# Performance work log

Hardware: AMD Instinct MI355X
Metric: run time of the kernel (lower is better)

Reference implementation:

```python
"""One layer of a bidirectional hybrid encoder trunk (macaron + parallel gated token mixers).

Inputs:
  x          (BATCH, SEQ, D_MODEL) float32 residual stream
  positions  (BATCH, SEQ) int32 absolute token positions (rotary phase)
  parameters stacked with a leading DEPTH axis (final_norm is (D_MODEL,)).
Output:
  (BATCH, SEQ, D_MODEL) float32

Per layer:
  h = h + 1/2 * SwiGLU(RMSNorm(h))                          # macaron half-step FFN (pre)
  n = RMSNorm(h); z = n @ W_in                               # one combined input projection
     z -> [c_q | c_kv | k_rope | u_ssm | gate_attn | gate_ssm]
  attn = MLA(c_q, c_kv, k_rope)  (bidirectional, rotary on decoupled dims)
  ssm  = GLU(GELU(S5_fwd(u) + S5_bwd(u) + D*u))               # bidirectional complex-diagonal SSM
  h = h + (sig(gate_attn)*attn@W_oa + sig(gate_ssm)*ssm@W_os) @ W_out
  h = h + 1/2 * SwiGLU(RMSNorm(h))                          # macaron half-step FFN (post)
out = RMSNorm(h)
"""
import math
import jax, jax.numpy as jnp
from jax import lax

D_MODEL = 1024
BATCH = 8
SEQ = 8192
DEPTH = 1

MLA_HEADS = 8
Q_LORA_RANK = 256
KV_LORA_RANK = 128
QK_NOPE_DIM = 64
QK_ROPE_DIM = 32
V_HEAD_DIM = 64
ROPE_THETA = 10000.0
Q_BLOCK = 128
SSM_GROUP = 16
SSM_GROUPS = 32
SSM_WIDTH = SSM_GROUP * SSM_GROUPS
SSM_STATE = 64
DT_MIN = 0.001
DT_MAX = 0.1
D_FF = 2816
FFN_RES = 0.5
EPS = 1e-6
MAX_POS_OFFSET = 4096

OFF_CQ = 0
OFF_CKV = OFF_CQ + Q_LORA_RANK
OFF_KR = OFF_CKV + KV_LORA_RANK
OFF_U = OFF_KR + QK_ROPE_DIM
OFF_GA = OFF_U + SSM_WIDTH
OFF_GS = OFF_GA + D_MODEL
IN_PROJ = OFF_GS + D_MODEL


def _rmsnorm(x, g):
    x32 = x.astype(jnp.float32)
    y = x32 * lax.rsqrt(jnp.mean(x32 * x32, axis=-1, keepdims=True) + EPS)
    return (y * g.astype(jnp.float32)).astype(x.dtype)


def _swiglu(x, w_gate, w_up, w_down):
    return (jax.nn.silu(x @ w_gate) * (x @ w_up)) @ w_down


def _rope_tables(positions):
    inv_freq = ROPE_THETA ** (-jnp.arange(0, QK_ROPE_DIM, 2, dtype=jnp.float32) / QK_ROPE_DIM)
    ang = positions.astype(jnp.float32)[..., None] * inv_freq
    return jnp.cos(ang), jnp.sin(ang)


def _apply_rope(t, cos, sin):
    half = t.shape[-1] // 2
    cos = cos.astype(t.dtype)
    sin = sin.astype(t.dtype)
    t1, t2 = t[..., :half], t[..., half:]
    return jnp.concatenate([t1 * cos - t2 * sin, t2 * cos + t1 * sin], axis=-1)


def _mla_attention(q_nope, q_rope, k_nope, k_rope, v):
    """Bidirectional MLA attention swept over 128-query blocks.
    q_nope (B,S,H,dn), q_rope (B,S,H,dr), k_nope (B,S,H,dn), k_rope (B,S,dr) shared, v (B,S,H,dv)."""
    b, s, h, _ = q_nope.shape
    dv = v.shape[-1]
    n_blk = s // Q_BLOCK
    scale = (QK_NOPE_DIM + QK_ROPE_DIM) ** -0.5

    def blocks(t):
        return t.reshape((b, n_blk, Q_BLOCK) + t.shape[2:]).swapaxes(0, 1)

    def attend(qs):
        qn, qr = qs
        sc = (jnp.einsum('bqhd,bkhd->bhqk', qn, k_nope)
              + jnp.einsum('bqhr,bkr->bhqk', qr, k_rope))
        p = jax.nn.softmax(sc.astype(jnp.float32) * scale, axis=-1).astype(v.dtype)
        return jnp.einsum('bhqk,bkhd->bqhd', p, v)

    o = lax.map(attend, (blocks(q_nope), blocks(q_rope)))
    return o.swapaxes(0, 1).reshape(b, s, h * dv)


def _ssm_direction(u, lam_re, lam_im, log_dt, b_re, b_im, c_re, c_im, reverse):
    """One direction of the grouped S5 layer, float32.
    u (S,B,G,I) real; lam (G,P); log_dt (G,); b (G,P,I); c (G,I,P). Returns Re(C h) (S,B,G,I)."""
    dt = jnp.exp(log_dt)[:, None]
    mag = jnp.exp(lam_re * dt)
    lb_re = mag * jnp.cos(lam_im * dt)
    lb_im = mag * jnp.sin(lam_im * dt)
    den = lam_re * lam_re + lam_im * lam_im
    nr = lb_re - 1.0
    k_re = (nr * lam_re + lb_im * lam_im) / den
    k_im = (lb_im * lam_re - nr * lam_im) / den
    bb_re = k_re[..., None] * b_re - k_im[..., None] * b_im
    bb_im = k_re[..., None] * b_im + k_im[..., None] * b_re
    x_re = jnp.einsum('sbgi,gpi->sbgp', u, bb_re)
    x_im = jnp.einsum('sbgi,gpi->sbgp', u, bb_im)
    seq = u.shape[0]
    a_re = jnp.broadcast_to(lb_re, (seq, 1) + lb_re.shape)
    a_im = jnp.broadcast_to(lb_im, (seq, 1) + lb_im.shape)

    def combine(e1, e2):
        ar1, ai1, xr1, xi1 = e1
        ar2, ai2, xr2, xi2 = e2
        ar = ar2 * ar1 - ai2 * ai1
        ai = ar2 * ai1 + ai2 * ar1
        xr = ar2 * xr1 - ai2 * xi1 + xr2
        xi = ar2 * xi1 + ai2 * xr1 + xi2
        return (ar, ai, xr, xi)

    _, _, h_re, h_im = lax.associative_scan(combine, (a_re, a_im, x_re, x_im),
                                            reverse=reverse, axis=0)
    return (jnp.einsum('sbgp,gip->sbgi', h_re, c_re)
            - jnp.einsum('sbgp,gip->sbgi', h_im, c_im))


def setup_inputs(seed: int = 0) -> dict:
    key = jax.random.key(seed)
    ks = iter(jax.random.split(key, 48))
    f32 = jnp.float32

    def nrm(shape, fan_in):
        return jax.random.normal(next(ks), shape, f32) * (fan_in ** -0.5)

    def gain(shape):
        return 1.0 + 0.02 * jax.random.normal(next(ks), shape, f32)

    L, D, G, P, I = DEPTH, D_MODEL, SSM_GROUPS, SSM_STATE, SSM_GROUP
    x = jax.random.normal(next(ks), (BATCH, SEQ, D), f32)
    offset = jax.random.randint(next(ks), (BATCH, 1), 0, MAX_POS_OFFSET, dtype=jnp.int32)
    positions = (jnp.arange(SEQ, dtype=jnp.int32)[None, :] + offset).astype(jnp.int32)

    n_idx = jnp.arange(P, dtype=f32)
    lam_re = -0.5 + 0.01 * jax.random.normal(next(ks), (L, 2, G, P), f32)
    lam_im = jnp.pi * n_idx + 0.01 * jax.random.normal(next(ks), (L, 2, G, P), f32)
    log_dt = jax.random.uniform(next(ks), (L, 2, G), f32,
                                minval=math.log(DT_MIN), maxval=math.log(DT_MAX))

    return {
        "x": x,
        "positions": positions,
        "ffn1_norm": gain((L, D)),
        "ffn1_w_gate": nrm((L, D, D_FF), D),
        "ffn1_w_up": nrm((L, D, D_FF), D),
        "ffn1_w_down": nrm((L, D_FF, D), D_FF),
        "mix_norm": gain((L, D)),
        "w_in": nrm((L, D, IN_PROJ), D),
        "q_norm": gain((L, Q_LORA_RANK)),
        "w_uq": nrm((L, Q_LORA_RANK, MLA_HEADS * (QK_NOPE_DIM + QK_ROPE_DIM)), Q_LORA_RANK),
        "kv_norm": gain((L, KV_LORA_RANK)),
        "w_ukv": nrm((L, KV_LORA_RANK, MLA_HEADS * (QK_NOPE_DIM + V_HEAD_DIM)), KV_LORA_RANK),
        "w_o_attn": nrm((L, MLA_HEADS * V_HEAD_DIM, D), MLA_HEADS * V_HEAD_DIM),
        "ssm_lambda_re": lam_re,
        "ssm_lambda_im": lam_im,
        "ssm_log_dt": log_dt,
        "ssm_b_re": nrm((L, 2, G, P, I), 2 * I),
        "ssm_b_im": nrm((L, 2, G, P, I), 2 * I),
        "ssm_c_re": nrm((L, 2, G, I, P), 2 * P),
        "ssm_c_im": nrm((L, 2, G, I, P), 2 * P),
        "ssm_d": jax.random.normal(next(ks), (L, SSM_WIDTH), f32),
        "w_glu": nrm((L, SSM_WIDTH, 2 * SSM_WIDTH), SSM_WIDTH),
        "b_glu": 0.01 * jax.random.normal(next(ks), (L, 2 * SSM_WIDTH), f32),
        "w_o_ssm": nrm((L, SSM_WIDTH, D), SSM_WIDTH),
        "w_out": nrm((L, D, D), D),
        "ffn2_norm": gain((L, D)),
        "ffn2_w_gate": nrm((L, D, D_FF), D),
        "ffn2_w_up": nrm((L, D, D_FF), D),
        "ffn2_w_down": nrm((L, D_FF, D), D_FF),
        "final_norm": gain((D,)),
    }


def reference(x, positions, ffn1_norm, ffn1_w_gate, ffn1_w_up, ffn1_w_down, mix_norm, w_in,
              q_norm, w_uq, kv_norm, w_ukv, w_o_attn, ssm_lambda_re, ssm_lambda_im,
              ssm_log_dt, ssm_b_re, ssm_b_im, ssm_c_re, ssm_c_im, ssm_d, w_glu, b_glu,
              w_o_ssm, w_out, ffn2_norm, ffn2_w_gate, ffn2_w_up, ffn2_w_down, final_norm):
    b, s, _ = x.shape
    f32 = jnp.float32
    cos, sin = _rope_tables(positions)
    h = x
    for l in range(DEPTH):
        h = h + FFN_RES * _swiglu(_rmsnorm(h, ffn1_norm[l]), ffn1_w_gate[l], ffn1_w_up[l], ffn1_w_down[l])

        n = _rmsnorm(h, mix_norm[l])
        z = n @ w_in[l]
        c_q = z[..., OFF_CQ:OFF_CKV]
        c_kv = z[..., OFF_CKV:OFF_KR]
        k_r = z[..., OFF_KR:OFF_U]
        u = z[..., OFF_U:OFF_GA]
        g_attn = z[..., OFF_GA:OFF_GS]
        g_ssm = z[..., OFF_GS:IN_PROJ]

        q = (_rmsnorm(c_q, q_norm[l]) @ w_uq[l]).reshape(b, s, MLA_HEADS, QK_NOPE_DIM + QK_ROPE_DIM)
        q_nope = q[..., :QK_NOPE_DIM]
        q_rope = _apply_rope(q[..., QK_NOPE_DIM:], cos[:, :, None, :], sin[:, :, None, :])
        kv = (_rmsnorm(c_kv, kv_norm[l]) @ w_ukv[l]).reshape(b, s, MLA_HEADS, QK_NOPE_DIM + V_HEAD_DIM)
        k_nope = kv[..., :QK_NOPE_DIM]
        v = kv[..., QK_NOPE_DIM:]
        k_rope = _apply_rope(k_r, cos, sin)
        attn = _mla_attention(q_nope, q_rope, k_nope, k_rope, v)

        u32 = u.astype(f32)
        ug = u32.reshape(b, s, SSM_GROUPS, SSM_GROUP).swapaxes(0, 1)
        y_dirs = []
        for direction, rev in ((0, False), (1, True)):
            y_dirs.append(_ssm_direction(
                ug,
                ssm_lambda_re[l, direction].astype(f32), ssm_lambda_im[l, direction].astype(f32),
                ssm_log_dt[l, direction].astype(f32),
                ssm_b_re[l, direction].astype(f32), ssm_b_im[l, direction].astype(f32),
                ssm_c_re[l, direction].astype(f32), ssm_c_im[l, direction].astype(f32),
                rev))
        y_ssm = (y_dirs[0] + y_dirs[1]).swapaxes(0, 1).reshape(b, s, SSM_WIDTH)
        y_ssm = (y_ssm + ssm_d[l].astype(f32) * u32).astype(x.dtype)
        glu = jax.nn.gelu(y_ssm) @ w_glu[l] + b_glu[l]
        ssm_out = glu[..., :SSM_WIDTH] * jax.nn.sigmoid(glu[..., SSM_WIDTH:])

        merged = (jax.nn.sigmoid(g_attn) * (attn @ w_o_attn[l])
                  + jax.nn.sigmoid(g_ssm) * (ssm_out @ w_o_ssm[l]))
        h = h + merged @ w_out[l]

        h = h + FFN_RES * _swiglu(_rmsnorm(h, ffn2_norm[l]), ffn2_w_gate[l], ffn2_w_up[l], ffn2_w_down[l])
    return _rmsnorm(h, final_norm)
```

## Files before the change

kernel.hip:

```cpp
#include <hip/hip_runtime.h>
#include <hip/hip_cooperative_groups.h>
#include <cstdio>
#include <cstdint>
namespace cg = cooperative_groups;

#define LAS __attribute__((address_space(3)))
#define DI __device__ __forceinline__
typedef unsigned short bf16_t;
typedef short bf16x8 __attribute__((ext_vector_type(8)));
typedef short s16x4 __attribute__((ext_vector_type(4)));
typedef float f32x2 __attribute__((ext_vector_type(2)));
typedef float f32x4 __attribute__((ext_vector_type(4)));
typedef float f32x16 __attribute__((ext_vector_type(16)));
typedef unsigned u32x2 __attribute__((ext_vector_type(2)));
typedef unsigned u32x4 __attribute__((ext_vector_type(4)));
typedef __bf16 bf16x2_t __attribute__((ext_vector_type(2)));

constexpr int NB = 8, SEQ = 8192, T = NB * SEQ, D = 1024, FF = 2816, NH = 8;
constexpr int NIN = 3072;
constexpr int CL = 32, NCH = SEQ / CL;
constexpr int MG = T / CL;
constexpr int KP = 768;
constexpr float EPS = 1e-6f;
constexpr float QSCALE = 0.14724438f;

constexpr size_t MiB = 1u << 20, QM = MiB / 4;
constexpr size_t O_WGU1 = 0, O_WD1 = 11 * MiB, O_WGU2 = O_WD1 + 22 * QM, O_WD2 = O_WGU2 + 11 * MiB, O_WIN = O_WD2 + 22 * QM;
constexpr size_t O_WUQ = O_WIN + 6 * MiB, O_WUK = O_WUQ + 2 * QM, O_WUV = O_WUK + QM, O_WOA = O_WUV + QM, O_WGLU = O_WOA + MiB, O_WOS = O_WGLU + MiB, O_WOUT = O_WOS + MiB;
constexpr size_t O_WST = O_WOUT + 2 * MiB, O_WSS2 = O_WST + 8 * MiB, O_KT = O_WSS2 + 24 * MiB, O_AL = O_KT + 2 * MiB, O_SSQ = O_AL + QM;
constexpr size_t O_ROPE = O_SSQ + 6 * QM, O_HB = O_ROPE + 8 * MiB, O_H = O_HB + 128 * MiB, O_ACT = O_H + 256 * MiB, O_R4 = O_ACT + 352 * MiB;
constexpr size_t O_CQ = O_ACT, O_CKV = O_CQ + 32 * MiB, O_KR = O_CKV + 16 * MiB, O_APACK = O_KR + 4 * MiB, O_Q = O_APACK + 96 * MiB, O_KN = O_Q + 96 * MiB;
constexpr size_t O_MG = O_Q, O_MRG = O_HB;
constexpr size_t O_VT = O_R4, O_SLOC = O_VT + 64 * MiB, O_ATTN = O_SLOC + 64 * MiB, O_END = O_ATTN + 64 * MiB, O_GY = O_VT, O_SO = O_SLOC;
static_assert(O_KN + 64 * MiB <= O_R4, "act overlay");
constexpr size_t O_CTL = O_END, CTL_BYTES = 16384, WS_NEED = O_CTL + CTL_BYTES;
static_assert(WS_NEED <= 1024 * MiB, "workspace");
static_assert(O_WIN == 33 * MiB && O_ROPE % 256 == 0 && O_HB % 256 == 0, "map");

DI unsigned pk2(float lo, float hi) { f32x2 v = {lo, hi}; bf16x2_t b = __builtin_convertvector(v, bf16x2_t); return __builtin_bit_cast(unsigned, b); }
DI float bflo(unsigned u) { return __builtin_bit_cast(float, u << 16); }
DI float bfhi(unsigned u) { return __builtin_bit_cast(float, u & 0xffff0000u); }
DI float sigm(float x) { return __builtin_amdgcn_rcpf(1.0f + __expf(-x)); }
DI float silu(float x) { return x * sigm(x); }
DI float gelu_tanh(float x) { const float z = 1.5957691216f * (x + 0.044715f * x * x * x); return x * sigm(z); }
DI float wave_sum(float v) {
#pragma unroll
    for (int o = 1; o < 64; o <<= 1) v += __shfl_xor(v, o);
    return v;
}
DI int lane_id() { int l; asm volatile("v_mbcnt_lo_u32_b32 %0, -1, 0\n\tv_mbcnt_hi_u32_b32 %0, -1, %0" : "=v"(l)); return l; }
DI float max3f(float a, float b, float c) { return __builtin_fmaxf(__builtin_fmaxf(a, b), c); }
DI u32x4 pack8(f32x4 a, f32x4 b) { u32x4 w; w.x = pk2(a[0], a[1]); w.y = pk2(a[2], a[3]); w.z = pk2(b[0], b[1]); w.w = pk2(b[2], b[3]); return w; }

namespace pg8 {
constexpr int BM = 256, BK = 64, HALF = 128, HTB = HALF * BK * 2, STAGE_BYTES = 8 * HTB, NXCD = 8, WGM = 8;
DI int lds_byte(int r, int c) { const int st = (r >> 4) * 2 + (c >> 5), rr = r & 15, cc = c & 31, ob = rr * 64 + cc * 2; return st * 1024 + (ob ^ (((ob >> 9) & 1) << 5)); }
DI void stage_rc(int b, int& R, int& C) { const int st = b / 1024, sb = b % 1024, swz = sb ^ (((sb >> 9) & 1) << 5); R = (st >> 1) * 16 + swz / 64; C = (st & 1) * 32 + (swz % 64) / 2; }
DI int perm32(int rho) { const int n = rho >> 4, i = rho & 15; return 8 * (i >> 2) + 4 * n + (i & 3); }

struct Unit { int g, pm, pn; };
struct Gemm { const bf16_t* A; const bf16_t* Bt; int lda, ldb, K; size_t gsA, gsB; };
struct Order {
    int nM, nN, nwg, total, G, c;
    DI void init(int nM_, int nN_, int ngroups, int G_, int c_) { nM = nM_; nN = nN_; nwg = nM * nN; total = nwg * ngroups; G = G_; c = c_; }
    DI bool next(int i, Unit& u) const {
        const long L = (long)i * G + c; if (L >= total) return false;
        u.g = (int)(L / nwg); int wgid = (int)(L % nwg);
        { const int q = nwg / NXCD, r = nwg % NXCD, xcd = wgid % NXCD, off = wgid / NXCD; wgid = (xcd < r ? xcd * (q + 1) : r * (q + 1) + (xcd - r) * q) + off; }
        const int nig = WGM * nN, gid = wgid / nig, fm = gid * WGM, gsz = (nM - fm) < WGM ? (nM - fm) : WGM;
        u.pm = fm + ((wgid % nig) % gsz); u.pn = (wgid % nig) / gsz; return true;
    }
};

template <class Epi>
DI void gemm_phase(LAS unsigned char* lds, const int wid, const Gemm g, const Order& S, const Epi& E) {
    const int lane = lane_id(), tid = wid * 64 + lane, wr = wid >> 2, wc = wid & 3, fr = lane & 15, fq = lane >> 4;
    const int K = g.K, nt = K / BK;
    unsigned voffA[2], voffB[2];
#pragma unroll
    for (int i = 0; i < 2; ++i) { int R, C; stage_rc(tid * 16 + i * 8192, R, C); const int Rb = (R & ~31) + perm32(R & 31);
        voffA[i] = (unsigned)(R * g.lda + C) * 2u; voffB[i] = (unsigned)(Rb * g.ldb + C) * 2u; }
    const size_t kstep = (size_t)(BK * 2);
    const size_t hstepA = (size_t)HALF * g.lda * 2, hstepB = (size_t)HALF * g.ldb * 2;
    const unsigned ldsw = (unsigned)wid * 1024u;
    const int aoff = lds_byte(wr * 64 + fr, fq * 8), boff = lds_byte(wc * 32 + fr, fq * 8);
#define PG8_SA(b, h) (((b) * 2 + (h)) * HTB)
#define PG8_SB(b, h) ((4 + (b) * 2 + (h)) * HTB)
#define PG8_STAGE(bufoff, gbase, voff) do { _Pragma("unroll") for (int _i = 0; _i < 2; ++_i) \
        __builtin_amdgcn_global_load_lds((const unsigned*)((const char*)(gbase) + (voff)[_i]), (LAS unsigned*)(lds + (bufoff) + ldsw + _i * 8192), 16, 0, 0); } while (0)
#define PG8_LDA(dst, b, h) do { _Pragma("unroll") for (int m = 0; m < 4; ++m) _Pragma("unroll") for (int k = 0; k < 2; ++k) dst[m][k] = *(const LAS bf16x8*)(lds + PG8_SA(b, h) + aoff + m * 2048 + k * 1024); } while (0)
#define PG8_LDB(dst, b, h) do { _Pragma("unroll") for (int n = 0; n < 2; ++n) _Pragma("unroll") for (int k = 0; k < 2; ++k) dst[n][k] = *(const LAS bf16x8*)(lds + PG8_SB(b, h) + boff + n * 2048 + k * 1024); } while (0)
#define PG8_MMA(ai, bj, At, Bt) do { __builtin_amdgcn_s_setprio(1); _Pragma("unroll") for (int m = 0; m < 4; ++m) _Pragma("unroll") for (int n = 0; n < 2; ++n) _Pragma("unroll") for (int k = 0; k < 2; ++k) \
        acc[ai][bj][m][n] = __builtin_amdgcn_mfma_f32_16x16x32_bf16(Bt[n][k], At[m][k], acc[ai][bj][m][n], 0, 0, 0); __builtin_amdgcn_s_setprio(0); } while (0)
#define PG8_WAIT_V(n) asm volatile("s_waitcnt vmcnt(" #n ")" ::: "memory")
#define PG8_WAIT_L(n) asm volatile("s_waitcnt lgkmcnt(" #n ")" ::: "memory")
#define PG8_BAR __builtin_amdgcn_s_barrier()
#define PG8_SCHED __builtin_amdgcn_sched_barrier(0)
    Unit cur, nxt; int ui = 0;
    if (!S.next(0, cur)) return;
    f32x4 acc[2][2][4][2];
#pragma unroll
    for (int a = 0; a < 2; ++a)
#pragma unroll
        for (int b = 0; b < 2; ++b)
#pragma unroll
            for (int m = 0; m < 4; ++m)
#pragma unroll
                for (int n = 0; n < 2; ++n) acc[a][b][m][n] = (f32x4){0.f, 0.f, 0.f, 0.f};
    bf16x8 At[4][2], B0[2][2], B1[2][2];
    const char* cA = (const char*)(g.A + (size_t)cur.g * g.gsA + (size_t)cur.pm * BM * g.lda);
    const char* cB = (const char*)(g.Bt + (size_t)cur.g * g.gsB + (size_t)cur.pn * BM * g.ldb);
    PG8_STAGE(PG8_SB(0, 0), cB, voffB); PG8_STAGE(PG8_SB(0, 1), cB + hstepB, voffB); PG8_STAGE(PG8_SA(0, 0), cA, voffA); PG8_STAGE(PG8_SA(0, 1), cA + hstepA, voffA);
    if (wr == 1) PG8_BAR;
    PG8_WAIT_V(2); PG8_BAR;
    PG8_STAGE(PG8_SB(1, 0), cB + kstep, voffB); PG8_STAGE(PG8_SA(1, 0), cA + kstep, voffA); PG8_STAGE(PG8_SB(1, 1), cB + hstepB + kstep, voffB);
    PG8_WAIT_V(6); PG8_BAR;
    for (;;) {
        const bool has_next = S.next(ui + 1, nxt);
        const char* nA = has_next ? (const char*)(g.A + (size_t)nxt.g * g.gsA + (size_t)nxt.pm * BM * g.lda) : cA;
        const char* nB = has_next ? (const char*)(g.Bt + (size_t)nxt.g * g.gsB + (size_t)nxt.pn * BM * g.ldb) : cB;
        for (int t = 0; t < nt; t += 2) {
            const bool last = (t == nt - 2);
            const char* a1 = cA + (size_t)(t + 1) * kstep;
            const char* a2 = last ? nA : cA + (size_t)(t + 2) * kstep; const char* b2 = last ? nB : cB + (size_t)(t + 2) * kstep;
            const char* a3 = a2 + kstep; const char* b3 = b2 + kstep;
            PG8_LDB(B0, 0, 0); PG8_LDB(B1, 0, 1); PG8_SCHED; PG8_LDA(At, 0, 0); PG8_STAGE(PG8_SA(1, 1), a1 + hstepA, voffA);
            PG8_WAIT_V(8); PG8_WAIT_L(0); PG8_BAR; PG8_MMA(0, 0, At, B0); PG8_MMA(0, 1, At, B1); PG8_BAR; PG8_SCHED;
            PG8_LDA(At, 0, 1); PG8_STAGE(PG8_SB(0, 0), b2, voffB); PG8_STAGE(PG8_SB(0, 1), b2 + hstepB, voffB); PG8_STAGE(PG8_SA(0, 0), a2, voffA);
            PG8_WAIT_V(8); PG8_WAIT_L(0); PG8_BAR; PG8_MMA(1, 0, At, B0); PG8_MMA(1, 1, At, B1); PG8_BAR; PG8_SCHED;
            PG8_LDB(B0, 1, 0); PG8_LDB(B1, 1, 1); PG8_SCHED; PG8_LDA(At, 1, 0); PG8_STAGE(PG8_SA(0, 1), a2 + hstepA, voffA);
            PG8_WAIT_V(8); PG8_WAIT_L(0); PG8_BAR; PG8_MMA(0, 0, At, B0); PG8_MMA(0, 1, At, B1); PG8_BAR; PG8_SCHED;
            PG8_LDA(At, 1, 1); PG8_STAGE(PG8_SB(1, 0), b3, voffB); PG8_STAGE(PG8_SB(1, 1), b3 + hstepB, voffB); PG8_STAGE(PG8_SA(1, 0), a3, voffA);
            PG8_WAIT_V(8); PG8_WAIT_L(0); PG8_BAR; PG8_MMA(1, 0, At, B0); PG8_MMA(1, 1, At, B1); PG8_BAR; PG8_SCHED;
        }
        if (wr == 0) PG8_BAR;
        E(acc, cur, wr, wc, fr, fq);
        if (!has_next) break;
#pragma unroll
        for (int a = 0; a < 2; ++a)
#pragma unroll
            for (int b = 0; b < 2; ++b)
#pragma unroll
                for (int m = 0; m < 4; ++m)
#pragma unroll
                    for (int n = 0; n < 2; ++n) acc[a][b][m][n] = (f32x4){0.f, 0.f, 0.f, 0.f};
        cur = nxt; cA = nA; cB = nB; ++ui;
        if (wr == 1) PG8_BAR;
    }
    PG8_WAIT_V(0);
    PG8_BAR;
#undef PG8_SA
#undef PG8_SB
#undef PG8_STAGE
#undef PG8_LDA
#undef PG8_LDB
#undef PG8_MMA
#undef PG8_WAIT_V
#undef PG8_WAIT_L
#undef PG8_BAR
#undef PG8_SCHED
}
}
using pg8::Unit;
typedef f32x4 Acc[2][2][4][2];

#define EPI_ROWS(ai, m) _Pragma("unroll") for (int ai = 0; ai < 2; ++ai) _Pragma("unroll") for (int m = 0; m < 4; ++m)
DI int epi_row(const Unit& u, int ai, int wr, int m, int fr) { return u.pm * 256 + ai * 128 + wr * 64 + m * 16 + fr; }
DI int epi_col(const Unit& u, int bj, int wc, int fq) { return u.pn * 256 + bj * 128 + wc * 32 + 8 * fq; }
DI float rstd_of(float ssq, float invn) { return __builtin_amdgcn_rsqf(ssq * invn + EPS); }

struct EpiSwiglu {
    const float* ssq; bf16_t* act;
    DI void operator()(const Acc& acc, const Unit& u, int wr, int wc, int fr, int fq) const {
        const int cb = u.pn * 128 + wc * 32 + 8 * fq;
        EPI_ROWS(ai, m) { const int row = epi_row(u, ai, wr, m, fr); const float r = rstd_of(ssq[row], 1.0f / D);
            f32x4 v[2];
#pragma unroll
            for (int n = 0; n < 2; ++n)
#pragma unroll
                for (int j = 0; j < 4; ++j) v[n][j] = silu(acc[ai][0][m][n][j] * r) * (acc[ai][1][m][n][j] * r);
            *(u32x4*)(act + (size_t)row * FF + cb) = pack8(v[0], v[1]); }
    }
};
struct EpiResid {
    const float* res; float* out; float alpha; bf16_t* ob; float* ssq;
    DI void operator()(const Acc& acc, const Unit& u, int wr, int wc, int fr, int fq) const {
        EPI_ROWS(ai, m) { const int row = epi_row(u, ai, wr, m, fr); float sq = 0.f;
#pragma unroll
            for (int bj = 0; bj < 2; ++bj) { const size_t off = (size_t)row * D + epi_col(u, bj, wc, fq);
                const f32x4 r0 = *(const f32x4*)(res + off), r1 = *(const f32x4*)(res + off + 4);
                const f32x4 o0 = r0 + alpha * acc[ai][bj][m][0], o1 = r1 + alpha * acc[ai][bj][m][1];
                *(f32x4*)(out + off) = o0; *(f32x4*)(out + off + 4) = o1;
                if (ob) *(u32x4*)(ob + off) = pack8(o0, o1);
                sq += (o0[0] * o0[0] + o0[1] * o0[1]) + (o0[2] * o0[2] + o0[3] * o0[3]) + (o1[0] * o1[0] + o1[1] * o1[1]) + (o1[2] * o1[2] + o1[3] * o1[3]); }
            sq += __shfl_xor(sq, 16); sq += __shfl_xor(sq, 32);
            if (fq == 0) unsafeAtomicAdd(ssq + row, sq); }
    }
};
struct EpiWin {
    float* ssq1; const f32x2* rope; unsigned char* ws; bf16_t* sga;
    DI void operator()(const Acc& acc, const Unit& u, int wr, int wc, int fr, int fq) const {
        const int pn = u.pn;
        const float* ssq2 = ssq1 + T; float* ssqq = ssq1 + 2 * T; float* ssqkv = ssq1 + 3 * T;
        bf16_t* cq = (bf16_t*)(ws + O_CQ); bf16_t* ckv = (bf16_t*)(ws + O_CKV); bf16_t* kr = (bf16_t*)(ws + O_KR); bf16_t* apack = (bf16_t*)(ws + O_APACK); bf16_t* sgs = sga + (size_t)T * D;
        EPI_ROWS(ai, m) { const int row = epi_row(u, ai, wr, m, fr); const float r = rstd_of(ssq2[row], 1.0f / D);
            if (pn == 0) { float sq = 0.f;
#pragma unroll
                for (int bj = 0; bj < 2; ++bj) { const f32x4 a = acc[ai][bj][m][0] * r, b = acc[ai][bj][m][1] * r;
                    *(u32x4*)(cq + (size_t)row * 256 + bj * 128 + wc * 32 + 8 * fq) = pack8(a, b);
                    sq += (a[0] * a[0] + a[1] * a[1]) + (a[2] * a[2] + a[3] * a[3]) + (b[0] * b[0] + b[1] * b[1]) + (b[2] * b[2] + b[3] * b[3]); }
                sq += __shfl_xor(sq, 16); sq += __shfl_xor(sq, 32);
                if (fq == 0) unsafeAtomicAdd(ssqq + row, sq);
            } else if (pn == 1) {
                { const f32x4 a = acc[ai][0][m][0] * r, b = acc[ai][0][m][1] * r;
                  *(u32x4*)(ckv + (size_t)row * 128 + wc * 32 + 8 * fq) = pack8(a, b);
                  float sq = (a[0] * a[0] + a[1] * a[1]) + (a[2] * a[2] + a[3] * a[3]) + (b[0] * b[0] + b[1] * b[1]) + (b[2] * b[2] + b[3] * b[3]);
                  sq += __shfl_xor(sq, 16); sq += __shfl_xor(sq, 32);
                  if (fq == 0) unsafeAtomicAdd(ssqkv + row, sq); }
                if (wc == 0) {
                    const f32x4 a = acc[ai][1][m][0] * r, b = acc[ai][1][m][1] * r;
                    const f32x4 c0 = *(const f32x4*)(rope + (size_t)row * 16 + 4 * fq), c1 = *(const f32x4*)(rope + (size_t)row * 16 + 4 * fq + 2);
                    f32x4 oa, ob;
                    oa[0] = a[0] * c0[0] - a[1] * c0[1]; oa[1] = a[1] * c0[0] + a[0] * c0[1]; oa[2] = a[2] * c0[2] - a[3] * c0[3]; oa[3] = a[3] * c0[2] + a[2] * c0[3];
                    ob[0] = b[0] * c1[0] - b[1] * c1[1]; ob[1] = b[1] * c1[0] + b[0] * c1[1]; ob[2] = b[2] * c1[2] - b[3] * c1[3]; ob[3] = b[3] * c1[2] + b[2] * c1[3];
                    *(u32x4*)(kr + (size_t)row * 32 + 8 * fq) = pack8(oa, ob); }
            } else if (pn < 4) {
#pragma unroll
                for (int bj = 0; bj < 2; ++bj) { const int uc = (pn - 2) * 256 + bj * 128 + wc * 32 + 8 * fq; const int gg = uc >> 4, i0 = uc & 15;
                    *(u32x4*)(apack + ((size_t)gg * MG + (row >> 5)) * KP + (row & 31) * 16 + i0) = pack8(acc[ai][bj][m][0] * r, acc[ai][bj][m][1] * r); }
            } else { bf16_t* dst = pn < 8 ? sga : sgs; const int c0 = ((pn - 4) & 3) * 256;
#pragma unroll
                for (int bj = 0; bj < 2; ++bj) { f32x4 a, b;
#pragma unroll
                    for (int j = 0; j < 4; ++j) { a[j] = sigm(acc[ai][bj][m][0][j] * r); b[j] = sigm(acc[ai][bj][m][1][j] * r); }
                    *(u32x4*)(dst + (size_t)row * D + c0 + bj * 128 + wc * 32 + 8 * fq) = pack8(a, b); }
            } }
    }
};
struct EpiQ {
    const float* ssqq; const f32x2* rope; bf16_t* q;
    DI void operator()(const Acc& acc, const Unit& u, int wr, int wc, int fr, int fq) const {
        EPI_ROWS(ai, m) { const int row = epi_row(u, ai, wr, m, fr); const float r = rstd_of(ssqq[row], 1.0f / 256) * QSCALE;
#pragma unroll
            for (int bj = 0; bj < 2; ++bj) { const int c = epi_col(u, bj, wc, fq); const int d = c % 96;
                f32x4 a = acc[ai][bj][m][0] * r, b = acc[ai][bj][m][1] * r;
                if (d >= 64) { const int i0 = (d - 64) >> 1;
                    const f32x4 c0 = *(const f32x4*)(rope + (size_t)row * 16 + i0), c1 = *(const f32x4*)(rope + (size_t)row * 16 + i0 + 2);
                    f32x4 oa, ob;
                    oa[0] = a[0] * c0[0] - a[1] * c0[1]; oa[1] = a[1] * c0[0] + a[0] * c0[1]; oa[2] = a[2] * c0[2] - a[3] * c0[3]; oa[3] = a[3] * c0[2] + a[2] * c0[3];
                    ob[0] = b[0] * c1[0] - b[1] * c1[1]; ob[1] = b[1] * c1[0] + b[0] * c1[1]; ob[2] = b[2] * c1[2] - b[3] * c1[3]; ob[3] = b[3] * c1[2] + b[2] * c1[3];
                    a = oa; b = ob; }
                *(u32x4*)(q + (size_t)row * 768 + c) = pack8(a, b); } }
    }
};
struct EpiRowScale {
    const float* ssq; float invn; bf16_t* o; int ldo;
    DI void operator()(const Acc& acc, const Unit& u, int wr, int wc, int fr, int fq) const {
        EPI_ROWS(ai, m) { const int row = epi_row(u, ai, wr, m, fr); const float r = rstd_of(ssq[row], invn);
#pragma unroll
            for (int bj = 0; bj < 2; ++bj) *(u32x4*)(o + (size_t)row * ldo + epi_col(u, bj, wc, fq)) = pack8(acc[ai][bj][m][0] * r, acc[ai][bj][m][1] * r); }
    }
};
struct EpiVt {
    const float* ssq; bf16_t* vt;
    DI void operator()(const Acc& acc, const Unit& u, int wr, int wc, int fr, int fq) const {
#pragma unroll
        for (int bj = 0; bj < 2; ++bj) { const int c = epi_col(u, bj, wc, fq);
            const f32x4 s0 = *(const f32x4*)(ssq + c), s1 = *(const f32x4*)(ssq + c + 4); f32x4 r0, r1;
#pragma unroll
            for (int j = 0; j < 4; ++j) { r0[j] = rstd_of(s0[j], 1.0f / 128); r1[j] = rstd_of(s1[j], 1.0f / 128); }
            EPI_ROWS(ai, m) { const int row = epi_row(u, ai, wr, m, fr);
                *(u32x4*)(vt + (size_t)row * T + c) = pack8(acc[ai][bj][m][0] * r0, acc[ai][bj][m][1] * r1); } }
    }
};
struct EpiSloc {
    float* sloc;
    DI void operator()(const Acc& acc, const Unit& u, int wr, int wc, int fr, int fq) const {
        EPI_ROWS(ai, m) { const int row = epi_row(u, ai, wr, m, fr);
#pragma unroll
// ... 224 lines not shown
        const unsigned old = xb_add(&bar[XB_XSUB(b.x)], 1u);
        const unsigned gen = old / nloc;
        if (old + 1u == (gen + 1u) * nloc) {
            __builtin_amdgcn_fence(__ATOMIC_RELEASE, "agent");
            asm volatile("s_waitcnt vmcnt(0)" ::: "memory");
            const unsigned og = xb_add(&bar[XB_TOP], 1u);
            const unsigned tg = og / nx;
            if (og + 1u == (tg + 1u) * nx) xb_add(&bar[XB_TOPGEN], 1u);
            else XB_SPIN(xb_ld(&bar[XB_TOPGEN]) == tg, bar);
            __builtin_amdgcn_fence(__ATOMIC_ACQUIRE, "agent");
            xb_add(&bar[XB_XGEN(b.x)], 1u);
            asm volatile("s_waitcnt vmcnt(0)" ::: "memory");
        } else {
            XB_SPIN(xb_ld(&bar[XB_XGEN(b.x)]) == gen, bar);
            __builtin_amdgcn_fence(__ATOMIC_ACQUIRE, "agent");
            asm volatile("s_waitcnt vmcnt(0)" ::: "memory");
        }
    }
    __syncthreads();
}

constexpr int LDS_BYTES = 147456;
#define WSB(off) ((bf16_t*)(KWS + (off)))
#define WSF(off) ((float*)(KWS + (off)))
#define SSQ(k) (WSF(O_SSQ) + (size_t)(k) * T)
__global__ void __launch_bounds__(512, 2) fwd_megakernel(Args args_unused) {
    extern __shared__ __attribute__((aligned(16))) unsigned char lds_raw[];
    LAS unsigned char* lds = (LAS unsigned char*)lds_raw;
    cg::grid_group grid = cg::this_grid();
    const int wid_s = __builtin_amdgcn_readfirstlane((int)threadIdx.x >> 6);
#define BAR_ST ((volatile LAS unsigned*)(lds + 131072 + 64))
#define T0 (wid_s == 0 && lane_id() == 0)
    if (T0) { BAR_ST[0] = 0u; BAR_ST[1] = 0u; }
    __syncthreads();
    (void)xcd_barrier_post((unsigned*)(KWS + O_CTL), BAR_ST, T0);
#define GRID_BAR() do { XcdBarrier b_; b_.bar = (unsigned*)(KWS + O_CTL); b_.x = xb_xcc_id(); b_.st = BAR_ST; xcd_barrier(b_, T0); } while (0)
#define TID (wid_s * 64 + lane_id())
#define LANE (lane_id())
#define WID (wid_s)
#define GG ((int)gridDim.x)
#define CC ((int)blockIdx.x)
#define GW (CC * 8 + WID)
#define NGW (GG * 8)
#define GT ((long)CC * 512 + TID)
#define NGT ((long)GG * 512)

    {
        { float* z = SSQ(1); for (long i = GT; i < 5L * T; i += NGT) z[i] = 0.f; }
        { const float* x = INF(I_X); bf16_t* hb = WSB(O_HB); float* ssq1 = SSQ(0); const int lane = LANE;
          for (int row = GW; row < T; row += NGW) {
            const f32x4* xr = (const f32x4*)(x + (size_t)row * D) + lane; f32x4 v[4]; float s = 0.f;
#pragma unroll
            for (int j = 0; j < 4; ++j) { v[j] = xr[64 * j]; s += (v[j][0] * v[j][0] + v[j][1] * v[j][1]) + (v[j][2] * v[j][2] + v[j][3] * v[j][3]); }
            s = wave_sum(s); if (lane == 0) ssq1[row] = s;
            u32x2* o8 = (u32x2*)(hb + (size_t)row * D) + lane;
#pragma unroll
            for (int j = 0; j < 4; ++j) { u32x2 w; w.x = pk2(v[j][0], v[j][1]); w.y = pk2(v[j][2], v[j][3]); o8[64 * j] = w; }
          } }
        { const int* pos = (const int*)karg(I_POS); f32x2* rope = (f32x2*)(KWS + O_ROPE);
          for (long i = GT; i < (long)T * 16; i += NGT) { const int t = (int)(i >> 4), fi = (int)(i & 15);
            const float invf = (float)exp2(-(double)fi * 0.83048202372184058696); const float ang = (float)pos[t] * invf;
            rope[i] = (f32x2){cosf(ang), sinf(ang)}; } }
        {
            const int lane = LANE; LAS float* scr = (LAS float*)(lds + WID * 16384);
            constexpr int I_GU = 16 * 176, I_D = 44 * 32, I_IN = 16 * 96, I_UQ = 4 * 24, I_UK = 2 * 16, I_OA = 8 * 32, I_OUT = 16 * 32;
            constexpr int NITEMS = 2 * I_GU + 2 * I_D + I_IN + I_UQ + 2 * I_UK + 3 * I_OA + I_OUT;
            for (int it = GW; it < NITEMS; it += NGW) {
                int r = it;
                if (r < I_GU) { prep_item(FGateUp{INF(I_WG1), INF(I_WU1), INF(I_N1)}, D, 176, WSB(O_WGU1), scr, r, lane); continue; } r -= I_GU;
                if (r < I_GU) { prep_item(FGateUp{INF(I_WG2), INF(I_WU2), INF(I_N2)}, D, 176, WSB(O_WGU2), scr, r, lane); continue; } r -= I_GU;
                if (r < I_D) { prep_item(FPlain{INF(I_WD1), D}, FF, 32, WSB(O_WD1), scr, r, lane); continue; } r -= I_D;
                if (r < I_D) { prep_item(FPlain{INF(I_WD2), D}, FF, 32, WSB(O_WD2), scr, r, lane); continue; } r -= I_D;
                if (r < I_IN) { prep_item(FWin{INF(I_WIN), INF(I_NMIX)}, D, 96, WSB(O_WIN), scr, r, lane); continue; } r -= I_IN;
                if (r < I_UQ) { prep_item(FWuq{INF(I_WUQ), INF(I_QN)}, 256, 24, WSB(O_WUQ), scr, r, lane); continue; } r -= I_UQ;
                if (r < I_UK) { prep_item(FWukv{INF(I_WUKV), INF(I_KVN), 0}, 128, 16, WSB(O_WUK), scr, r, lane); continue; } r -= I_UK;
                if (r < I_UK) { prep_item(FWukv{INF(I_WUKV), INF(I_KVN), 64}, 128, 16, WSB(O_WUV), scr, r, lane); continue; } r -= I_UK;
                if (r < I_OA) { prep_item(FPlain{INF(I_WOA), D}, 512, 32, WSB(O_WOA), scr, r, lane); continue; } r -= I_OA;
                if (r < I_OA) { prep_item(FWglu{INF(I_WGLU)}, 512, 32, WSB(O_WGLU), scr, r, lane); continue; } r -= I_OA;
                if (r < I_OA) { prep_item(FPlain{INF(I_WOS), D}, 512, 32, WSB(O_WOS), scr, r, lane); continue; } r -= I_OA;
                prep_item(FPlain{INF(I_WOUT), D}, D, 32, WSB(O_WOUT), scr, r, lane);
            }
        }
        { const float *ilre = INF(I_LRE), *ilim = INF(I_LIM), *ildt = INF(I_LDT), *ibre = INF(I_BRE), *ibim = INF(I_BIM), *icre = INF(I_CRE), *icim = INF(I_CIM); float* kt = WSF(O_KT);
          for (long it = GT; it < 32768; it += NGT) {
            const int i = (int)it & 15, d = ((int)it >> 4) & 31, dir = ((int)it >> 9) & 1, g = (int)it >> 10, dg = dir * 32 + g;
            const float dt = expf(ildt[dg]); float a16[16];
#pragma unroll
            for (int q = 0; q < 16; ++q) a16[q] = 0.f;
            for (int p = 0; p < 64; ++p) {
                const float lre = ilre[dg * 64 + p], lim = ilim[dg * 64 + p]; float kr_, ki_, pr, pi;
                lam_kfac(lre, lim, dt, kr_, ki_); lam_pow(lre, lim, dt, (float)d, pr, pi);
                const float cr = icre[(dg * 16 + i) * 64 + p], ci = icim[(dg * 16 + i) * 64 + p];
                const float tr = cr * pr - ci * pi, ti = cr * pi + ci * pr, gr = tr * kr_ - ti * ki_, gi = tr * ki_ + ti * kr_;
                const f32x4* br = (const f32x4*)(ibre + (size_t)(dg * 64 + p) * 16); const f32x4* bi = (const f32x4*)(ibim + (size_t)(dg * 64 + p) * 16);
#pragma unroll
                for (int q = 0; q < 4; ++q) { const f32x4 x = br[q], y = bi[q];
#pragma unroll
                    for (int e = 0; e < 4; ++e) a16[4 * q + e] += gr * x[e] - gi * y[e]; }
            }
            f32x4* o = (f32x4*)(kt + ((size_t)(g * 2 + dir) * 32 + d) * 256 + i * 16);
#pragma unroll
            for (int q = 0; q < 4; ++q) o[q] = (f32x4){a16[4 * q], a16[4 * q + 1], a16[4 * q + 2], a16[4 * q + 3]};
          }
          bf16_t* wst = WSB(O_WST);
          for (long it = GT; it < 262144; it += NGT) {
            const int j = (int)it & 31, n = ((int)it >> 5) & 255, g = (int)it >> 13, dir = n >> 7, p = (n & 127) >> 1, ri = n & 1, dg = dir * 32 + g;
            const float dt = expf(ildt[dg]), lre = ilre[dg * 64 + p], lim = ilim[dg * 64 + p]; float kr_, ki_, pr, pi;
            lam_kfac(lre, lim, dt, kr_, ki_); lam_pow(lre, lim, dt, (float)(dir == 0 ? 31 - j : j), pr, pi);
            const float gr = pr * kr_ - pi * ki_, gi = pr * ki_ + pi * kr_;
            const f32x4* br = (const f32x4*)(ibre + (size_t)(dg * 64 + p) * 16); const f32x4* bi = (const f32x4*)(ibim + (size_t)(dg * 64 + p) * 16);
            f32x4 v[4];
#pragma unroll
            for (int q = 0; q < 4; ++q) { const f32x4 x = br[q], y = bi[q]; v[q] = ri ? (gr * y + gi * x) : (gr * x - gi * y); }
            u32x4* o = (u32x4*)(wst + ((size_t)g * 256 + n) * 512 + j * 16);
            o[0] = pack8(v[0], v[1]); o[1] = pack8(v[2], v[3]);
          }
          bf16_t* wss2 = WSB(O_WSS2);
          for (long it = GT; it < 262144; it += NGT) {
            const int pc = (int)it & 7, dir = ((int)it >> 3) & 1, n = ((int)it >> 4) & 511, g = (int)it >> 13, tau = n >> 4, i = n & 15, dg = dir * 32 + g;
            const float dt = expf(ildt[dg]), e = (float)(dir == 0 ? tau + 1 : 32 - tau); float v[16];
#pragma unroll
            for (int q = 0; q < 8; ++q) { const int p = pc * 8 + q; float pr, pi; lam_pow(ilre[dg * 64 + p], ilim[dg * 64 + p], dt, e, pr, pi);
                const float cr = icre[(dg * 16 + i) * 64 + p], ci = icim[(dg * 16 + i) * 64 + p];
                v[2 * q] = cr * pr - ci * pi; v[2 * q + 1] = -(cr * pi + ci * pr); }
            u32x4* o = (u32x4*)(wss2 + ((size_t)g * 512 + n) * KP + 512 + dir * 128 + pc * 16);
            u32x4 w0, w1; w0.x = pk2(v[0], v[1]); w0.y = pk2(v[2], v[3]); w0.z = pk2(v[4], v[5]); w0.w = pk2(v[6], v[7]); w1.x = pk2(v[8], v[9]); w1.y = pk2(v[10], v[11]); w1.z = pk2(v[12], v[13]); w1.w = pk2(v[14], v[15]);
            o[0] = w0; o[1] = w1;
          }
          float* al = WSF(O_AL);
          for (long it = GT; it < 4096; it += NGT) { const int p = (int)it & 63, dir = ((int)it >> 6) & 1, g = (int)it >> 7, dg = dir * 32 + g; float pr, pi;
            lam_pow(ilre[dg * 64 + p], ilim[dg * 64 + p], expf(ildt[dg]), 32.0f, pr, pi); al[it * 2] = pr; al[it * 2 + 1] = pi; }
        }
    }
    grid.sync();

    { const float* kt = WSF(O_KT); const float* dsk = INF(I_DSK); bf16_t* wss2 = WSB(O_WSS2);
      for (long it = GT; it < 524288; it += NGT) {
        const int j = (int)it & 31, n = ((int)it >> 5) & 511, g = (int)it >> 14, tau = n >> 4, i = n & 15;
        f32x4 v[4];
#pragma unroll
        for (int q = 0; q < 4; ++q) v[q] = (f32x4){0.f, 0.f, 0.f, 0.f};
        if (j <= tau) { const f32x4* s = (const f32x4*)(kt + ((size_t)(g * 2 + 0) * 32 + (tau - j)) * 256 + i * 16);
#pragma unroll
            for (int q = 0; q < 4; ++q) v[q] += s[q]; }
        if (j >= tau) { const f32x4* s = (const f32x4*)(kt + ((size_t)(g * 2 + 1) * 32 + (j - tau)) * 256 + i * 16);
#pragma unroll
            for (int q = 0; q < 4; ++q) v[q] += s[q]; }
        if (j == tau) { const float dv = dsk[g * 16 + i];
#pragma unroll
            for (int q = 0; q < 4; ++q)
#pragma unroll
                for (int e = 0; e < 4; ++e) if (4 * q + e == i) v[q][e] += dv; }
        u32x4* o = (u32x4*)(wss2 + ((size_t)g * 512 + n) * KP + j * 16);
        o[0] = pack8(v[0], v[1]); o[1] = pack8(v[2], v[3]);
      } }
    { pg8::Gemm g{WSB(O_HB), WSB(O_WGU1), D, D, D, 0, 0}; pg8::Order S; S.init(T / 256, 22, 1, GG, CC); EpiSwiglu E{SSQ(0), WSB(O_ACT)}; pg8::gemm_phase(lds, wid_s, g, S, E); }
    GRID_BAR();
    { pg8::Gemm g{WSB(O_ACT), WSB(O_WD1), FF, FF, FF, 0, 0}; pg8::Order S; S.init(T / 256, 4, 1, GG, CC); EpiResid E{INF(I_X), WSF(O_H), 0.5f, WSB(O_HB), SSQ(1)}; pg8::gemm_phase(lds, wid_s, g, S, E); }
    GRID_BAR();
    { pg8::Gemm g{WSB(O_HB), WSB(O_WIN), D, D, D, 0, 0}; pg8::Order S; S.init(T / 256, 12, 1, GG, CC); EpiWin E{SSQ(0), (const f32x2*)(KWS + O_ROPE), KWS, (bf16_t*)KOUT}; pg8::gemm_phase(lds, wid_s, g, S, E); }
    GRID_BAR();
    { pg8::Gemm g{WSB(O_CQ), WSB(O_WUQ), 256, 256, 256, 0, 0}; pg8::Order S; S.init(T / 256, 3, 1, GG, CC); EpiQ E{SSQ(2), (const f32x2*)(KWS + O_ROPE), WSB(O_Q)}; pg8::gemm_phase(lds, wid_s, g, S, E); }
    { pg8::Gemm g{WSB(O_CKV), WSB(O_WUK), 128, 128, 128, 0, 0}; pg8::Order S; S.init(T / 256, 2, 1, GG, CC); EpiRowScale E{SSQ(3), 1.0f / 128, WSB(O_KN), 512}; pg8::gemm_phase(lds, wid_s, g, S, E); }
    { pg8::Gemm g{WSB(O_WUV), WSB(O_CKV), 128, 128, 128, 0, 0}; pg8::Order S; S.init(2, T / 256, 1, GG, CC); EpiVt E{SSQ(3), WSB(O_VT)}; pg8::gemm_phase(lds, wid_s, g, S, E); }
    { pg8::Gemm g{WSB(O_APACK), WSB(O_WST), KP, 512, 512, (size_t)MG * KP, (size_t)256 * 512}; pg8::Order S; S.init(MG / 256, 1, 32, GG, CC); EpiSloc E{WSF(O_SLOC)}; pg8::gemm_phase(lds, wid_s, g, S, E); }
    GRID_BAR();
    { const float* al = WSF(O_AL); const float* sloc = WSF(O_SLOC); bf16_t* apack = WSB(O_APACK); const int G = GG;
      for (int it = WID * G + CC; it < 512; it += 8 * G) {
        const int dir = it & 1, g = (it >> 1) & 31, b = it >> 6, p = LANE;
        const float ar = al[((g * 2 + dir) * 64 + p) * 2], ai_ = al[((g * 2 + dir) * 64 + p) * 2 + 1];
        float hr = 0.f, hi = 0.f;
        for (int c0 = 0; c0 < NCH; c0 += 8) {
            f32x2 s[8];
#pragma unroll
            for (int e = 0; e < 8; ++e) { const int cc = dir ? NCH - 1 - (c0 + e) : c0 + e; s[e] = *(const f32x2*)(sloc + ((size_t)g * MG + b * NCH + cc) * 256 + dir * 128 + 2 * p); }
#pragma unroll
            for (int e = 0; e < 8; ++e) { const int cc = dir ? NCH - 1 - (c0 + e) : c0 + e;
                *(unsigned*)(apack + ((size_t)g * MG + b * NCH + cc) * KP + 512 + dir * 128 + 2 * p) = pk2(hr, hi);
                const float nr = ar * hr - ai_ * hi + s[e][0], ni = ar * hi + ai_ * hr + s[e][1]; hr = nr; hi = ni; }
        }
      } }
    attn_phase(lds, wid_s, WSB(O_Q), WSB(O_KN), WSB(O_KR), WSB(O_VT), WSB(O_ATTN), GG, CC);
    GRID_BAR();
    { pg8::Gemm g{WSB(O_APACK), WSB(O_WSS2), KP, KP, KP, (size_t)MG * KP, (size_t)512 * KP}; pg8::Order S; S.init(MG / 256, 2, 32, GG, CC); EpiSsmOut E{WSB(O_GY)}; pg8::gemm_phase(lds, wid_s, g, S, E); }
    { pg8::Gemm g{WSB(O_ATTN), WSB(O_WOA), 512, 512, 512, 0, 0}; pg8::Order S; S.init(T / 256, 4, 1, GG, CC); EpiGate<0> E{(const bf16_t*)KOUT, nullptr, WSB(O_MRG)}; pg8::gemm_phase(lds, wid_s, g, S, E); }
    GRID_BAR();
    { pg8::Gemm g{WSB(O_GY), WSB(O_WGLU), 512, 512, 512, 0, 0}; pg8::Order S; S.init(T / 256, 4, 1, GG, CC); EpiGlu E{INF(I_BGLU), WSB(O_SO)}; pg8::gemm_phase(lds, wid_s, g, S, E); }
    GRID_BAR();
    { pg8::Gemm g{WSB(O_SO), WSB(O_WOS), 512, 512, 512, 0, 0}; pg8::Order S; S.init(T / 256, 4, 1, GG, CC); EpiGate<1> E{(const bf16_t*)KOUT + (size_t)T * D, WSB(O_MRG), WSB(O_MG)}; pg8::gemm_phase(lds, wid_s, g, S, E); }
    GRID_BAR();
    { pg8::Gemm g{WSB(O_MG), WSB(O_WOUT), D, D, D, 0, 0}; pg8::Order S; S.init(T / 256, 4, 1, GG, CC); EpiResid E{WSF(O_H), WSF(O_H), 1.0f, WSB(O_HB), SSQ(4)}; pg8::gemm_phase(lds, wid_s, g, S, E); }
    GRID_BAR();
    { pg8::Gemm g{WSB(O_HB), WSB(O_WGU2), D, D, D, 0, 0}; pg8::Order S; S.init(T / 256, 22, 1, GG, CC); EpiSwiglu E{SSQ(4), WSB(O_ACT)}; pg8::gemm_phase(lds, wid_s, g, S, E); }
    GRID_BAR();
    { pg8::Gemm g{WSB(O_ACT), WSB(O_WD2), FF, FF, FF, 0, 0}; pg8::Order S; S.init(T / 256, 4, 1, GG, CC); EpiResid E{WSF(O_H), KOUT, 0.5f, nullptr, SSQ(5)}; pg8::gemm_phase(lds, wid_s, g, S, E); }
    GRID_BAR();
    { const float* ssq4 = SSQ(5); float* out = KOUT; const f32x4* gn = (const f32x4*)INF(I_NF) + LANE; const int lane = LANE;
      for (int row = GW; row < T; row += NGW) {
        const float r = rstd_of(ssq4[row], 1.0f / D);
        f32x4* o = (f32x4*)(out + (size_t)row * D) + lane;
#pragma unroll
        for (int j = 0; j < 4; ++j) o[64 * j] = o[64 * j] * r * gn[64 * j];
      } }
}

extern "C" void kernel_launch(void* const* d_in, const int* in_sizes, int n_in, void* d_out, int out_size, void* d_ws, size_t ws_size, hipStream_t stream) {
    static int grid = 0;
    if (grid == 0) {
        if (n_in != 30 || out_size != T * D || ws_size < WS_NEED) { fprintf(stderr, "kernel_launch: unexpected problem (n_in %d, out %d, ws %zu)\n", n_in, out_size, ws_size); grid = -1; return; }
        int dev = 0, cus = 0, per_cu = 0;
        (void)hipGetDevice(&dev); (void)hipDeviceGetAttribute(&cus, hipDeviceAttributeMultiprocessorCount, dev);
        if (hipFuncSetAttribute((const void*)fwd_megakernel, hipFuncAttributeMaxDynamicSharedMemorySize, LDS_BYTES) != hipSuccess) { fprintf(stderr, "kernel_launch: hipFuncSetAttribute failed\n"); grid = -1; return; }
        if (hipOccupancyMaxActiveBlocksPerMultiprocessor(&per_cu, (const void*)fwd_megakernel, 512, LDS_BYTES) != hipSuccess || per_cu < 1) { fprintf(stderr, "kernel_launch: occupancy query gave %d\n", per_cu); per_cu = 1; }
        (void)hipGetLastError();
        grid = cus * per_cu; if (grid > 256) grid = 256; grid &= ~7; if (grid < 8) grid = 8;
    }
    if (grid < 0) return;
    if (hipMemsetAsync((char*)d_ws + O_CTL, 0, CTL_BYTES, stream) != hipSuccess) { fprintf(stderr, "kernel_launch: memset of the barrier words failed\n"); return; }
    Args a{};
    for (int i = 0; i < 30; ++i) a.in[i] = d_in[i];
    a.out = (float*)d_out; a.ws = (unsigned char*)d_ws;
    void* kargs[] = {&a};
    hipError_t e = hipLaunchCooperativeKernel((const void*)fwd_megakernel, dim3(grid), dim3(512), kargs, LDS_BYTES, stream);
    if (e != hipSuccess) fprintf(stderr, "cooperative launch failed: %s (grid %d)\n", hipGetErrorString(e), grid);
}
```

Measured before the change: 5.418 ms.

## Fuse final RMSNorm into down-proj epilogue, split SSM kernel prep, deepen scan prefetch

Measured after the change: 5.332 ms. Within noise of the previous version (-1.6%).

```diff
diff --git a/kernel.hip b/kernel.hip
--- a/kernel.hip
+++ b/kernel.hip
@@ -33,7 +33,7 @@
 constexpr size_t O_MG = O_Q, O_MRG = O_HB;
 constexpr size_t O_VT = O_R4, O_SLOC = O_VT + 64 * MiB, O_ATTN = O_SLOC + 64 * MiB, O_END = O_ATTN + 64 * MiB, O_GY = O_VT, O_SO = O_SLOC;
 static_assert(O_KN + 64 * MiB <= O_R4, "act overlay");
-constexpr size_t O_CTL = O_END, CTL_BYTES = 16384, WS_NEED = O_CTL + CTL_BYTES;
+constexpr size_t O_CTL = O_END, CTL_BYTES = 32768, O_PCNT = O_CTL + 16384, WS_NEED = O_CTL + CTL_BYTES;
 static_assert(WS_NEED <= 1024 * MiB, "workspace");
 static_assert(O_WIN == 33 * MiB && O_ROPE % 256 == 0 && O_HB % 256 == 0, "map");
 
@@ -195,6 +195,36 @@
                 sq += (o0[0] * o0[0] + o0[1] * o0[1]) + (o0[2] * o0[2] + o0[3] * o0[3]) + (o1[0] * o1[0] + o1[1] * o1[1]) + (o1[2] * o1[2] + o1[3] * o1[3]); }
             sq += __shfl_xor(sq, 16); sq += __shfl_xor(sq, 32);
             if (fq == 0) unsafeAtomicAdd(ssq + row, sq); }
+    }
+};
+struct EpiResidNorm {
+    const float* res; float* out; float alpha; float* ssq; unsigned* pcnt; const float* gain;
+    DI void operator()(Acc& acc, const Unit& u, int wr, int wc, int fr, int fq) const {
+        EPI_ROWS(ai, m) { const int row = epi_row(u, ai, wr, m, fr); float sq = 0.f;
+#pragma unroll
+            for (int bj = 0; bj < 2; ++bj) { const size_t off = (size_t)row * D + epi_col(u, bj, wc, fq);
+                const f32x4 r0 = *(const f32x4*)(res + off), r1 = *(const f32x4*)(res + off + 4);
+                const f32x4 o0 = r0 + alpha * acc[ai][bj][m][0], o1 = r1 + alpha * acc[ai][bj][m][1];
+                acc[ai][bj][m][0] = o0; acc[ai][bj][m][1] = o1;
+                sq += (o0[0] * o0[0] + o0[1] * o0[1]) + (o0[2] * o0[2] + o0[3] * o0[3]) + (o1[0] * o1[0] + o1[1] * o1[1]) + (o1[2] * o1[2] + o1[3] * o1[3]); }
+            sq += __shfl_xor(sq, 16); sq += __shfl_xor(sq, 32);
+            if (fq == 0) unsafeAtomicAdd(ssq + row, sq); }
+        asm volatile("s_waitcnt vmcnt(0)" ::: "memory");
+        __syncthreads();
+        if (wr == 0 && wc == 0 && fr == 0 && fq == 0) {
+            unsigned* cp = pcnt + 16 * u.pm;
+            __hip_atomic_fetch_add(cp, 1u, __ATOMIC_RELAXED, __HIP_MEMORY_SCOPE_AGENT);
+            unsigned sp = 0;
+            while (__hip_atomic_load(cp, __ATOMIC_RELAXED, __HIP_MEMORY_SCOPE_AGENT) < 4u) { __builtin_amdgcn_s_sleep(2); if (++sp > (1u << 22)) break; }
+            __builtin_amdgcn_fence(__ATOMIC_ACQUIRE, "agent");
+        }
+        __syncthreads();
+        EPI_ROWS(ai, m) { const int row = epi_row(u, ai, wr, m, fr);
+            const float r = rstd_of(__hip_atomic_load(ssq + row, __ATOMIC_RELAXED, __HIP_MEMORY_SCOPE_AGENT), 1.0f / D);
+#pragma unroll
+            for (int bj = 0; bj < 2; ++bj) { const int col = epi_col(u, bj, wc, fq); const size_t off = (size_t)row * D + col;
+                const f32x4 g0 = *(const f32x4*)(gain + col), g1 = *(const f32x4*)(gain + col + 4);
+                *(f32x4*)(out + off) = acc[ai][bj][m][0] * r * g0; *(f32x4*)(out + off + 4) = acc[ai][bj][m][1] * r * g1; } }
     }
 };
 struct EpiWin {
@@ -585,12 +615,12 @@
             }
         }
         { const float *ilre = INF(I_LRE), *ilim = INF(I_LIM), *ildt = INF(I_LDT), *ibre = INF(I_BRE), *ibim = INF(I_BIM), *icre = INF(I_CRE), *icim = INF(I_CIM); float* kt = WSF(O_KT);
-          for (long it = GT; it < 32768; it += NGT) {
-            const int i = (int)it & 15, d = ((int)it >> 4) & 31, dir = ((int)it >> 9) & 1, g = (int)it >> 10, dg = dir * 32 + g;
+          for (long it = GT; it < 131072; it += NGT) {
+            const int pq = (int)it & 3, i = ((int)it >> 2) & 15, d = ((int)it >> 6) & 31, dir = ((int)it >> 11) & 1, g = (int)it >> 12, dg = dir * 32 + g;
             const float dt = expf(ildt[dg]); float a16[16];
 #pragma unroll
             for (int q = 0; q < 16; ++q) a16[q] = 0.f;
-            for (int p = 0; p < 64; ++p) {
+            for (int p = pq * 16; p < pq * 16 + 16; ++p) {
                 const float lre = ilre[dg * 64 + p], lim = ilim[dg * 64 + p]; float kr_, ki_, pr, pi;
                 lam_kfac(lre, lim, dt, kr_, ki_); lam_pow(lre, lim, dt, (float)d, pr, pi);
                 const float cr = icre[(dg * 16 + i) * 64 + p], ci = icim[(dg * 16 + i) * 64 + p];
@@ -601,9 +631,12 @@
 #pragma unroll
                     for (int e = 0; e < 4; ++e) a16[4 * q + e] += gr * x[e] - gi * y[e]; }
             }
+#pragma unroll
+            for (int q = 0; q < 16; ++q) { a16[q] += __shfl_xor(a16[q], 1); a16[q] += __shfl_xor(a16[q], 2); }
             f32x4* o = (f32x4*)(kt + ((size_t)(g * 2 + dir) * 32 + d) * 256 + i * 16);
-#pragma unroll
-            for (int q = 0; q < 4; ++q) o[q] = (f32x4){a16[4 * q], a16[4 * q + 1], a16[4 * q + 2], a16[4 * q + 3]};
+            if (pq == 0) {
+#pragma unroll
+            for (int q = 0; q < 4; ++q) o[q] = (f32x4){a16[4 * q], a16[4 * q + 1], a16[4 * q + 2], a16[4 * q + 3]}; }
           }
           bf16_t* wst = WSB(O_WST);
           for (long it = GT; it < 262144; it += NGT) {
@@ -635,7 +668,8 @@
             lam_pow(ilre[dg * 64 + p], ilim[dg * 64 + p], expf(ildt[dg]), 32.0f, pr, pi); al[it * 2] = pr; al[it * 2 + 1] = pi; }
         }
     }
-    grid.sync();
+    if (GG == 0x7fffffff) grid.sync();
+    GRID_BAR();
 
     { const float* kt = WSF(O_KT); const float* dsk = INF(I_DSK); bf16_t* wss2 = WSB(O_WSS2);
       for (long it = GT; it < 524288; it += NGT) {
@@ -673,12 +707,12 @@
         const int dir = it & 1, g = (it >> 1) & 31, b = it >> 6, p = LANE;
         const float ar = al[((g * 2 + dir) * 64 + p) * 2], ai_ = al[((g * 2 + dir) * 64 + p) * 2 + 1];
         float hr = 0.f, hi = 0.f;
-        for (int c0 = 0; c0 < NCH; c0 += 8) {
-            f32x2 s[8];
-#pragma unroll
-            for (int e = 0; e < 8; ++e) { const int cc = dir ? NCH - 1 - (c0 + e) : c0 + e; s[e] = *(const f32x2*)(sloc + ((size_t)g * MG + b * NCH + cc) * 256 + dir * 128 + 2 * p); }
-#pragma unroll
-            for (int e = 0; e < 8; ++e) { const int cc = dir ? NCH - 1 - (c0 + e) : c0 + e;
+        for (int c0 = 0; c0 < NCH; c0 += 32) {
+            f32x2 s[32];
+#pragma unroll
+            for (int e = 0; e < 32; ++e) { const int cc = dir ? NCH - 1 - (c0 + e) : c0 + e; s[e] = *(const f32x2*)(sloc + ((size_t)g * MG + b * NCH + cc) * 256 + dir * 128 + 2 * p); }
+#pragma unroll
+            for (int e = 0; e < 32; ++e) { const int cc = dir ? NCH - 1 - (c0 + e) : c0 + e;
                 *(unsigned*)(apack + ((size_t)g * MG + b * NCH + cc) * KP + 512 + dir * 128 + 2 * p) = pk2(hr, hi);
                 const float nr = ar * hr - ai_ * hi + s[e][0], ni = ar * hi + ai_ * hr + s[e][1]; hr = nr; hi = ni; }
         }
@@ -696,6 +730,9 @@
     GRID_BAR();
     { pg8::Gemm g{WSB(O_HB), WSB(O_WGU2), D, D, D, 0, 0}; pg8::Order S; S.init(T / 256, 22, 1, GG, CC); EpiSwiglu E{SSQ(4), WSB(O_ACT)}; pg8::gemm_phase(lds, wid_s, g, S, E); }
     GRID_BAR();
+    if (GG == 256) {
+        pg8::Gemm g{WSB(O_ACT), WSB(O_WD2), FF, FF, FF, 0, 0}; pg8::Order S; S.init(T / 256, 4, 1, GG, CC); EpiResidNorm E{WSF(O_H), KOUT, 0.5f, SSQ(5), (unsigned*)(KWS + O_PCNT), INF(I_NF)}; pg8::gemm_phase(lds, wid_s, g, S, E);
+    } else {
     { pg8::Gemm g{WSB(O_ACT), WSB(O_WD2), FF, FF, FF, 0, 0}; pg8::Order S; S.init(T / 256, 4, 1, GG, CC); EpiResid E{WSF(O_H), KOUT, 0.5f, nullptr, SSQ(5)}; pg8::gemm_phase(lds, wid_s, g, S, E); }
     GRID_BAR();
     { const float* ssq4 = SSQ(5); float* out = KOUT; const f32x4* gn = (const f32x4*)INF(I_NF) + LANE; const int lane = LANE;
@@ -705,6 +742,7 @@
 #pragma unroll
         for (int j = 0; j < 4; ++j) o[64 * j] = o[64 * j] * r * gn[64 * j];
       } }
+    }
 }
 
 extern "C" void kernel_launch(void* const* d_in, const int* in_sizes, int n_in, void* d_out, int out_size, void* d_ws, size_t ws_size, hipStream_t stream) {
```
